# Optimization experiments

Hardware: AMD Instinct MI355X
Metric: run time of the kernel (lower is better)

Reference implementation:

```python
"""Two-layer hybrid decoder trunk (YOCO-style dual path), adaLN-conditioned.

Layer 0 (mixer A): pre-RMSNorm + adaLN -> short gated convolution
    y = W_out( B * conv_w3( C * (W_in x) ) ), with a causal depthwise width-3 conv,
    followed by a squared-ReLU MLP sub-layer.
Shared K/V: computed once from the residual stream after the last A layer
    (RMSNorm + adaLN shift/scale -> one combined projection that yields the K/V of
    all three NSA branches; compressed keys/values come from an MLP over
    overlapping blocks; keys get per-head RMS norm).
Layer 1 (mixer B): pre-RMSNorm + adaLN -> native sparse attention with
    compressed-block, gathered top-k selected-block and sliding-window branches,
    combined by learned sigmoid gates, then a squared-ReLU MLP sub-layer.
Every sub-layer: x <- x + gate(c) * f(rmsnorm(x) * (1 + scale(c)) + shift(c)).
No positional encoding (NoPE); everything is causal.

Inputs: x (BATCH, SEQ, D_MODEL), c (BATCH, D_MODEL), plus parameters.
Output: (BATCH, SEQ, D_MODEL).
"""
import jax, jax.numpy as jnp
from jax import lax
import numpy as np

D_MODEL = 1024
BATCH = 8
SEQ = 2048
DEPTH = 2

N_A_LAYERS = DEPTH // 2
N_B_LAYERS = DEPTH - N_A_LAYERS
CONV_WIDTH = 3
D_FF = 4 * D_MODEL
HEAD_DIM = 64
N_HEADS = D_MODEL // HEAD_DIM
N_KV_GROUPS = 4
HEADS_PER_GROUP = N_HEADS // N_KV_GROUPS
N_BRANCH = 3
CMP_BLOCK = 32
CMP_STRIDE = 16
CMP_HIDDEN = 4 * HEAD_DIM
SEL_BLOCK = 64
N_SEL = 16
WINDOW = 512
Q_BLOCK = 64
EPS = 1e-6
NEG = -1e30
BIG = 1e30


def rms_norm(x, gain):
    xf = x.astype(jnp.float32)
    y = xf * lax.rsqrt(jnp.mean(xf * xf, axis=-1, keepdims=True) + EPS)
    return (y * gain.astype(jnp.float32)).astype(x.dtype)


def modulate(h, shift, scale):
    return h * (1 + scale[:, None, :]) + shift[:, None, :]


def masked_softmax(s, mask):
    s = jnp.where(mask, s.astype(jnp.float32), NEG)
    p = jnp.where(mask, jnp.exp(s - jnp.max(s, axis=-1, keepdims=True)), 0.0)
    return p / jnp.maximum(jnp.sum(p, axis=-1, keepdims=True), 1e-30)


def short_conv_mixer(h, w_in, conv_w, w_out):
    gate_b, gate_c, u = jnp.split(h @ w_in, 3, axis=-1)
    v = gate_c * u
    v = lax.conv_general_dilated(
        v, conv_w[:, None, :], window_strides=(1,),
        padding=[(CONV_WIDTH - 1, 0)],
        dimension_numbers=("NWC", "WIO", "NWC"),
        feature_group_count=v.shape[-1])
    return (gate_b * v) @ w_out


def squared_relu_mlp(h, w1, w2):
    return jnp.square(jax.nn.relu(h @ w1)) @ w2


def n_compressed(seq):
    return (seq - CMP_BLOCK) // CMP_STRIDE + 1


def cmp_to_sel_matrix(seq):
    n_cmp, n_sel = n_compressed(seq), seq // SEL_BLOCK
    c0 = np.arange(n_cmp)[:, None] * CMP_STRIDE
    s0 = np.arange(n_sel)[None, :] * SEL_BLOCK
    ov = np.minimum(c0 + CMP_BLOCK, s0 + SEL_BLOCK) - np.maximum(c0, s0)
    return (np.clip(ov, 0, None) / CMP_BLOCK).astype(np.float32)


def shared_kv(h, w_kv, k_gain, cmp_pe, cmp_w1, cmp_w2):
    B, S, _ = h.shape
    kv = (h @ w_kv).reshape(B, S, 2 * N_BRANCH, N_KV_GROUPS, HEAD_DIM)
    kv = kv.transpose(2, 0, 3, 1, 4)
    kc_raw, vc_raw, ks, vs, kw, vw = kv[0], kv[1], kv[2], kv[3], kv[4], kv[5]
    n_cmp = n_compressed(S)
    idx = np.arange(n_cmp)[:, None] * CMP_STRIDE + np.arange(CMP_BLOCK)[None, :]

    def compress(t, pe, w1, w2):
        blk = t[:, :, idx, :] + pe
        blk = blk.reshape(B, N_KV_GROUPS, n_cmp, CMP_BLOCK * HEAD_DIM)
        return jax.nn.gelu(blk @ w1) @ w2

    kc = rms_norm(compress(kc_raw, cmp_pe[0], cmp_w1[0], cmp_w2[0]), k_gain[0])
    vc = compress(vc_raw, cmp_pe[1], cmp_w1[1], cmp_w2[1])
    ks = rms_norm(ks, k_gain[1])
    kw = rms_norm(kw, k_gain[2])
    pad = ((0, 0), (0, 0), (WINDOW, 0), (0, 0))
    return kc, vc, ks, vs, jnp.pad(kw, pad), jnp.pad(vw, pad)


def nsa_attention(h, w_qg, q_gain, w_o, kc, vc, ks, vs, kw, vw):
    B, S, _ = h.shape
    G, Hg = N_KV_GROUPS, HEADS_PER_GROUP
    qg = h @ w_qg
    q = qg[..., :N_HEADS * HEAD_DIM].reshape(B, S, N_HEADS, HEAD_DIM)
    q = rms_norm(q, q_gain) * (HEAD_DIM ** -0.5)
    q = q.reshape(B, S, G, Hg, HEAD_DIM).transpose(0, 2, 3, 1, 4)
    gates = jax.nn.sigmoid(qg[..., N_HEADS * HEAD_DIM:].astype(jnp.float32))
    gates = gates.reshape(B, S, G, Hg, N_BRANCH).transpose(0, 2, 3, 1, 4)

    n_cmp = kc.shape[2]
    n_sel = S // SEL_BLOCK
    n_top = min(N_SEL, n_sel)
    cmp_map = jnp.asarray(cmp_to_sel_matrix(S))
    cmp_end = jnp.arange(n_cmp) * CMP_STRIDE + CMP_BLOCK - 1
    sel_ids = jnp.arange(n_sel)
    b_ix = jnp.arange(B)[:, None, None, None]
    g_ix = jnp.arange(G)[None, :, None, None]

    def query_block(s0):
        qb = lax.dynamic_slice_in_dim(q, s0, Q_BLOCK, axis=3)
        gb = lax.dynamic_slice_in_dim(gates, s0, Q_BLOCK, axis=3)
        t = s0 + jnp.arange(Q_BLOCK)
        sc = jnp.einsum("bgkqd,bgnd->bgkqn", qb, kc)
        p_cmp = masked_softmax(sc, cmp_end[None, :] <= t[:, None])
        o_cmp = jnp.einsum("bgkqn,bgnd->bgkqd", p_cmp.astype(vc.dtype), vc)
        imp = jnp.einsum("bgkqn,nj->bgqj", p_cmp, cmp_map)
        cur = t[:, None] // SEL_BLOCK
        forced = (sel_ids[None] == 0) | (sel_ids[None] == cur) | (sel_ids[None] == cur - 1)
        causal = sel_ids[None] * SEL_BLOCK <= t[:, None]
        score = jnp.where(forced, BIG, jnp.where(causal, imp, NEG))
        _, top = lax.top_k(score, n_top)
        tok = (top[..., None] * SEL_BLOCK + jnp.arange(SEL_BLOCK)).reshape(
            B, G, Q_BLOCK, n_top * SEL_BLOCK)
        k_sel = ks[b_ix, g_ix, tok]
        v_sel = vs[b_ix, g_ix, tok]
        ss = jnp.einsum("bgkqd,bgqmd->bgkqm", qb, k_sel)
        p_sel = masked_softmax(ss, (tok <= t[:, None])[:, :, None])
        o_sel = jnp.einsum("bgkqm,bgqmd->bgkqd", p_sel.astype(v_sel.dtype), v_sel)
        k_win = lax.dynamic_slice_in_dim(kw, s0, WINDOW + Q_BLOCK, axis=2)
        v_win = lax.dynamic_slice_in_dim(vw, s0, WINDOW + Q_BLOCK, axis=2)
        kpos = s0 - WINDOW + jnp.arange(WINDOW + Q_BLOCK)
        wmask = ((kpos[None] <= t[:, None]) & (kpos[None] > t[:, None] - WINDOW)
                 & (kpos[None] >= 0))
        sw = jnp.einsum("bgkqd,bgnd->bgkqn", qb, k_win)
        p_win = masked_softmax(sw, wmask)
        o_win = jnp.einsum("bgkqn,bgnd->bgkqd", p_win.astype(v_win.dtype), v_win)
        o = gb[..., 0:1] * o_cmp + gb[..., 1:2] * o_sel + gb[..., 2:3] * o_win
        return o.astype(qb.dtype)

    starts = jnp.arange(S // Q_BLOCK) * Q_BLOCK
    out = lax.map(query_block, starts)
    out = out.transpose(1, 0, 4, 2, 3, 5).reshape(B, S, N_HEADS * HEAD_DIM)
    return out @ w_o


def setup_inputs(seed: int = 0) -> dict:
    key = jax.random.key(seed)
    ks = jax.random.split(key, 24)
    D, G = D_MODEL, N_KV_GROUPS
    nrm = jax.random.normal
    f32 = jnp.float32
    return {
        "x": nrm(ks[0], (BATCH, SEQ, D), f32),
        "c": nrm(ks[1], (BATCH, D), f32),
        "norm_gain": 1.0 + 0.1 * nrm(ks[2], (DEPTH, 2, D), f32),
        "w_ada": 0.5 * D ** -0.5 * nrm(ks[3], (DEPTH, D, 6 * D), f32),
        "b_ada": 0.01 * nrm(ks[4], (DEPTH, 6 * D), f32),
        "w_a_in": D ** -0.5 * nrm(ks[5], (N_A_LAYERS, D, 3 * D), f32),
        "conv_w": CONV_WIDTH ** -0.5 * nrm(ks[6], (N_A_LAYERS, CONV_WIDTH, D), f32),
        "w_a_out": D ** -0.5 * nrm(ks[7], (N_A_LAYERS, D, D), f32),
        "w_qg": D ** -0.5 * nrm(ks[8], (N_B_LAYERS, D, N_HEADS * HEAD_DIM + N_BRANCH * N_HEADS), f32),
        "q_gain": 1.0 + 0.1 * nrm(ks[9], (N_B_LAYERS, HEAD_DIM), f32),
        "w_o": (N_HEADS * HEAD_DIM) ** -0.5 * nrm(ks[10], (N_B_LAYERS, N_HEADS * HEAD_DIM, D), f32),
        "kv_norm_gain": 1.0 + 0.1 * nrm(ks[11], (D,), f32),
        "w_ada_kv": 0.5 * D ** -0.5 * nrm(ks[12], (D, 2 * D), f32),
        "b_ada_kv": 0.01 * nrm(ks[13], (2 * D,), f32),
        "w_kv": D ** -0.5 * nrm(ks[14], (D, 2 * N_BRANCH * G * HEAD_DIM), f32),
        "k_gain": 1.0 + 0.1 * nrm(ks[15], (N_BRANCH, HEAD_DIM), f32),
        "cmp_pe": 0.2 * nrm(ks[16], (2, CMP_BLOCK, HEAD_DIM), f32),
        "cmp_w1": (CMP_BLOCK * HEAD_DIM) ** -0.5 * nrm(ks[17], (2, CMP_BLOCK * HEAD_DIM, CMP_HIDDEN), f32),
        "cmp_w2": CMP_HIDDEN ** -0.5 * nrm(ks[18], (2, CMP_HIDDEN, HEAD_DIM), f32),
        "w_mlp1": D ** -0.5 * nrm(ks[19], (DEPTH, D, D_FF), f32),
        "w_mlp2": D_FF ** -0.5 * nrm(ks[20], (DEPTH, D_FF, D), f32),
    }


def reference(x, c, norm_gain, w_ada, b_ada, w_a_in, conv_w, w_a_out, w_qg, q_gain, w_o,
              kv_norm_gain, w_ada_kv, b_ada_kv, w_kv, k_gain, cmp_pe, cmp_w1, cmp_w2,
              w_mlp1, w_mlp2):
    c_act = jax.nn.silu(c)
    kvs = None
    for i in range(DEPTH):
        mod = c_act @ w_ada[i] + b_ada[i]
        sh1, sc1, g1, sh2, sc2, g2 = jnp.split(mod, 6, axis=-1)
        if i == N_A_LAYERS:
            sh_kv, sc_kv = jnp.split(c_act @ w_ada_kv + b_ada_kv, 2, axis=-1)
            h_kv = modulate(rms_norm(x, kv_norm_gain), sh_kv, sc_kv)
            kvs = shared_kv(h_kv, w_kv, k_gain, cmp_pe, cmp_w1, cmp_w2)
        h = modulate(rms_norm(x, norm_gain[i, 0]), sh1, sc1)
        if i < N_A_LAYERS:
            mix = short_conv_mixer(h, w_a_in[i], conv_w[i], w_a_out[i])
        else:
            j = i - N_A_LAYERS
            mix = nsa_attention(h, w_qg[j], q_gain[j], w_o[j], *kvs)
        x = x + g1[:, None, :] * mix
        h = modulate(rms_norm(x, norm_gain[i, 1]), sh2, sc2)
        x = x + g2[:, None, :] * squared_relu_mlp(h, w_mlp1[i], w_mlp2[i])
    return x
```

## Files before the change

kernel.hip:

```cpp
#include <hip/hip_runtime.h>
#include <cstdio>
#include <cstdint>
#include <cmath>

#ifndef MK_N_LAUNCHES
#define MK_N_LAUNCHES 1
#endif
constexpr int N_PHASES = 13;

#define LAS __attribute__((address_space(3)))
typedef unsigned short bf16_t;
typedef short bf16x8 __attribute__((ext_vector_type(8)));
typedef short s16x4 __attribute__((ext_vector_type(4)));
typedef float f32x2 __attribute__((ext_vector_type(2)));
typedef float f32x4 __attribute__((ext_vector_type(4)));
typedef float f32x16 __attribute__((ext_vector_type(16)));
typedef unsigned u32x4 __attribute__((ext_vector_type(4)));
typedef unsigned u32x2 __attribute__((ext_vector_type(2)));
typedef __bf16 bf16x2_t __attribute__((ext_vector_type(2)));

constexpr int BATCH = 8, SEQ = 2048, DM = 1024, FF = 4096, M_TOK = BATCH * SEQ;
constexpr int NKVQ = 2816;
constexpr float EPS = 1e-6f;
constexpr float QSCALE = 0.125f * 1.4426950408889634f;
// ... 7 lines not shown
constexpr size_t WS_WAIN = 2 * MiB, WS_WAOUT = 8 * MiB, WS_WM1 = 10 * MiB  , WS_WM2 = 26 * MiB  , WS_WKVQ = 42 * MiB, WS_WO = 48 * MiB, WS_WC1 = 50 * MiB;
constexpr size_t WS_R = 56 * MiB;
constexpr size_t SLAB = 16 * MiB;
constexpr size_t SO_GB = 0, SO_V = 4 * MiB, SO_Y = 8 * MiB;
constexpr size_t WS_H = WS_R;
constexpr size_t SO_Q = 0, SO_KV = 4 * MiB  , SO_O = 10 * MiB, SO_GATES = 14 * MiB  , SO_KC = 14 * MiB + 512 * 1024  , SO_VC = SO_KC + 65536;
constexpr size_t WS_A1 = 184 * MiB, WS_A2 = 216 * MiB, WS_END = 248 * MiB;

constexpr int LDS_BYTES = 147456;
constexpr int NWAVES = 8;

__device__ __forceinline__ unsigned cvtpk(float lo, float hi) { f32x2 v = {lo, hi}; bf16x2_t b = __builtin_convertvector(v, bf16x2_t); return __builtin_bit_cast(unsigned, b); }
__device__ __forceinline__ float bf_lo(unsigned u) { return __builtin_bit_cast(float, u << 16); }
__device__ __forceinline__ float bf_hi(unsigned u) { return __builtin_bit_cast(float, u & 0xffff0000u); }
__device__ __forceinline__ float wave_sum(float v) {
#pragma unroll
    for (int o = 1; o < 64; o <<= 1) v += __shfl_xor(v, o);
    return v;
}
#define LDS_WAIT() asm volatile("s_waitcnt lgkmcnt(0)" ::: "memory")
#define LAUNDER(x) asm volatile("" : "+v"(x))

namespace pg8 {
constexpr int BM = 256, BK = 64, HALF = 128, HTB = HALF * BK * 2, STAGE_BYTES = 8 * HTB, NXCD = 8, WGM = 8;
__host__ __device__ __forceinline__ int lds_byte(int r, int c) { const int st = (r >> 4) * 2 + (c >> 5), rr = r & 15, cc = c & 31, ob = rr * 64 + cc * 2; return st * 1024 + (ob ^ (((ob >> 9) & 1) << 5)); }
__host__ __device__ __forceinline__ void stage_rc(int b, int& R, int& C) { const int st = b / 1024, sb = b % 1024, swz = sb ^ (((sb >> 9) & 1) << 5); R = (st >> 1) * 16 + swz / 64; C = (st & 1) * 32 + (swz % 64) / 2; }
__host__ __device__ __forceinline__ int perm32(int rho) { const int n = rho >> 4, i = rho & 15; return 8 * (i >> 2) + 4 * n + (i & 3); }

struct Unit { int pm, pn; };
struct Gemm { const bf16_t* A; const bf16_t* A2; int pn_split; const bf16_t* Bt; int M, N, K; size_t abatch; };

struct StaticOrder {
    int nM, nN, nwg, G, c, ain;
    __device__ void init(int M, int N, int G_, int c_) { nM = M / BM; nN = N / BM; nwg = nM * nN; G = G_; c = c_; ain = 0; }
    __device__ void init_ain(int G_, int c_) { init(M_TOK, 3072, G_, c_); ain = 1; }
    __device__ bool next(int i, Unit& u) const {
        if (ain) { if (i >= 3) return false; const int x = c & 7, rk = c >> 3, p = rk >> 3; u.pm = 8 * x + (rk & 7); u.pn = (i == 2) ? p : 4 + 2 * p + i; return true; }
        const long L = (long)i * G + c; if (L >= nwg) return false;
        int wgid = (int)L; { const int q = nwg / NXCD, r = nwg % NXCD, xcd = wgid % NXCD, off = wgid / NXCD; wgid = (xcd < r ? xcd * (q + 1) : r * (q + 1) + (xcd - r) * q) + off; }
        const int nig = WGM * nN, gid = wgid / nig, fm = gid * WGM, gsz = (nM - fm) < WGM ? (nM - fm) : WGM;
        u.pm = fm + ((wgid % nig) % gsz); u.pn = (wgid % nig) / gsz; return true;
    }
};

template <class Epi>
__device__ __forceinline__ void gemm_phase(LAS unsigned char* lds, const Gemm g, const StaticOrder& S, const Epi& E) {
    const int tid = threadIdx.x, wid = __builtin_amdgcn_readfirstlane(tid >> 6), lane = tid & 63, wr = wid >> 2, wc = wid & 3, fr = lane & 15, fq = lane >> 4;
    const int K = g.K, nt = K / BK;
    unsigned voffA[2], voffB[2];
#pragma unroll
    for (int i = 0; i < 2; ++i) { int R, C; stage_rc(tid * 16 + i * 8192, R, C); const int Rb = Epi::PERM ? ((R & ~31) + perm32(R & 31)) : R;
        voffA[i] = (unsigned)(R * K + C) * 2u; voffB[i] = (unsigned)(Rb * K + C) * 2u; }
    const size_t kstep = (size_t)(BK * 2);
    const size_t hstep = (size_t)HALF * K * 2;
    const size_t tstep = 2 * hstep;
    const unsigned ldsw = (unsigned)wid * 1024u;
    const int aoff = lds_byte(wr * 64 + fr, fq * 8), boff = lds_byte(wc * 32 + fr, fq * 8);
#define PG8_SA(b, h) (((b) * 2 + (h)) * HTB)
#define PG8_SB(b, h) ((4 + (b) * 2 + (h)) * HTB)
// ... 1 lines not shown
        __builtin_amdgcn_global_load_lds((const unsigned*)((const char*)(gbase) + (voff)[_i]), (LAS unsigned*)(lds + (bufoff) + ldsw + _i * 8192), 16, 0, 0); } while (0)
#define PG8_LDA(dst, b, h) do { _Pragma("unroll") for (int m = 0; m < 4; ++m) _Pragma("unroll") for (int k = 0; k < 2; ++k) dst[m][k] = *(const LAS bf16x8*)(lds + PG8_SA(b, h) + aoff + m * 2048 + k * 1024); } while (0)
#define PG8_LDB(dst, b, h) do { _Pragma("unroll") for (int n = 0; n < 2; ++n) _Pragma("unroll") for (int k = 0; k < 2; ++k) dst[n][k] = *(const LAS bf16x8*)(lds + PG8_SB(b, h) + boff + n * 2048 + k * 1024); } while (0)
#define PG8_MMA(ai, bj, At, Bt) do { __builtin_amdgcn_s_setprio(1); _Pragma("unroll") for (int m = 0; m < 4; ++m) _Pragma("unroll") for (int n = 0; n < 2; ++n) _Pragma("unroll") for (int k = 0; k < 2; ++k) \
        acc[ai][bj][m][n] = __builtin_amdgcn_mfma_f32_16x16x32_bf16(Bt[n][k], At[m][k], acc[ai][bj][m][n], 0, 0, 0); __builtin_amdgcn_s_setprio(0); } while (0)
#define PG8_WAIT_V(n) asm volatile("s_waitcnt vmcnt(" #n ")" ::: "memory")
#define PG8_WAIT_L(n) asm volatile("s_waitcnt lgkmcnt(" #n ")" ::: "memory")
#define PG8_BAR __builtin_amdgcn_s_barrier()
#define PG8_SCHED __builtin_amdgcn_sched_barrier(0)
#define PG8_ABASE(u) ((const char*)((u).pn < g.pn_split ? g.A : g.A2) + (size_t)((u).pm >> 3) * g.abatch + (size_t)((u).pm & 7) * tstep)
    Unit cur, nxt; int ui = 0;
    if (!S.next(0, cur)) return;
    f32x4 acc[2][2][4][2];
#pragma unroll
    for (int a = 0; a < 2; ++a)
#pragma unroll
        for (int b = 0; b < 2; ++b)
#pragma unroll
            for (int m = 0; m < 4; ++m)
#pragma unroll
                for (int n = 0; n < 2; ++n) acc[a][b][m][n] = (f32x4){0.f, 0.f, 0.f, 0.f};
    bf16x8 At[4][2], B0[2][2], B1[2][2];
    const char* cA = PG8_ABASE(cur); const char* cB = (const char*)g.Bt + (size_t)cur.pn * tstep;
    PG8_STAGE(PG8_SB(0, 0), cB, voffB); PG8_STAGE(PG8_SB(0, 1), cB + hstep, voffB); PG8_STAGE(PG8_SA(0, 0), cA, voffA); PG8_STAGE(PG8_SA(0, 1), cA + hstep, voffA);
    if (wr == 1) PG8_BAR;
    PG8_WAIT_V(2); PG8_BAR;
    PG8_STAGE(PG8_SB(1, 0), cB + kstep, voffB); PG8_STAGE(PG8_SA(1, 0), cA + kstep, voffA); PG8_STAGE(PG8_SB(1, 1), cB + hstep + kstep, voffB);
    PG8_WAIT_V(6); PG8_BAR;
    for (;;) {
        const bool has_next = S.next(ui + 1, nxt);
        const char* nA = has_next ? PG8_ABASE(nxt) : cA; const char* nB = has_next ? (const char*)g.Bt + (size_t)nxt.pn * tstep : cB;
        for (int t = 0; t < nt; t += 2) {
            const bool last = (t == nt - 2);
            const char* a1 = cA + (size_t)(t + 1) * kstep;
            const char* a2 = last ? nA : cA + (size_t)(t + 2) * kstep; const char* b2 = last ? nB : cB + (size_t)(t + 2) * kstep;
            const char* a3 = a2 + kstep; const char* b3 = b2 + kstep;
            PG8_LDB(B0, 0, 0); PG8_LDB(B1, 0, 1); PG8_SCHED; PG8_LDA(At, 0, 0); PG8_STAGE(PG8_SA(1, 1), a1 + hstep, voffA);
            PG8_WAIT_V(8); PG8_WAIT_L(0); PG8_BAR; PG8_MMA(0, 0, At, B0); PG8_MMA(0, 1, At, B1); PG8_BAR; PG8_SCHED;
            PG8_LDA(At, 0, 1); PG8_STAGE(PG8_SB(0, 0), b2, voffB); PG8_STAGE(PG8_SB(0, 1), b2 + hstep, voffB); PG8_STAGE(PG8_SA(0, 0), a2, voffA);
            PG8_WAIT_V(8); PG8_WAIT_L(0); PG8_BAR; PG8_MMA(1, 0, At, B0); PG8_MMA(1, 1, At, B1); PG8_BAR; PG8_SCHED;
            PG8_LDB(B0, 1, 0); PG8_LDB(B1, 1, 1); PG8_SCHED; PG8_LDA(At, 1, 0); PG8_STAGE(PG8_SA(0, 1), a2 + hstep, voffA);
            PG8_WAIT_V(8); PG8_WAIT_L(0); PG8_BAR; PG8_MMA(0, 0, At, B0); PG8_MMA(0, 1, At, B1); PG8_BAR; PG8_SCHED;
            PG8_LDA(At, 1, 1); PG8_STAGE(PG8_SB(1, 0), b3, voffB); PG8_STAGE(PG8_SB(1, 1), b3 + hstep, voffB); PG8_STAGE(PG8_SA(1, 0), a3, voffA);
            PG8_WAIT_V(8); PG8_WAIT_L(0); PG8_BAR; PG8_MMA(1, 0, At, B0); PG8_MMA(1, 1, At, B1); PG8_BAR; PG8_SCHED;
        }
        if (wr == 0) PG8_BAR;
        E(acc, cur, wr, wc, fr, fq);
        if (!has_next) break;
#pragma unroll
        for (int a = 0; a < 2; ++a)
#pragma unroll
            for (int b = 0; b < 2; ++b)
#pragma unroll
                for (int m = 0; m < 4; ++m)
#pragma unroll
                    for (int n = 0; n < 2; ++n) acc[a][b][m][n] = (f32x4){0.f, 0.f, 0.f, 0.f};
        cur = nxt; cA = nA; cB = nB; ++ui;
        if (wr == 1) PG8_BAR;
    }
    PG8_WAIT_V(0);
    PG8_BAR;
#undef PG8_SA
#undef PG8_SB
#undef PG8_STAGE
#undef PG8_LDA
#undef PG8_LDB
#undef PG8_MMA
#undef PG8_WAIT_V
#undef PG8_WAIT_L
#undef PG8_BAR
#undef PG8_SCHED
#undef PG8_ABASE
}

typedef f32x4 Acc[2][2][4][2];

struct EpiAin {
    static constexpr bool PERM = true;
    static constexpr bool HAS_PRE = false; struct Pre {};
    unsigned char* slab0;
    const float* conv_w;
    __device__ __forceinline__ void operator()(const Acc& acc, const Unit& u, int wr, int wc, int fr, int fq) const {
        const int rip0 = wr * 64 + fr;
        const int row0 = (u.pm & 7) * BM + rip0;
        unsigned char* slab = slab0 + (size_t)(u.pm >> 3) * SLAB;
        bf16_t* V = (bf16_t*)(slab + SO_V);
        if (u.pn < 4) {
            bf16_t* Y = (bf16_t*)(slab + SO_Y); bf16_t* GBH = (bf16_t*)(slab + SO_GB) + (size_t)(u.pm & 7) * 2 * DM;
            const int col0 = u.pn * BM + wc * 32 + 8 * fq;
#pragma unroll
            for (int bj = 0; bj < 2; ++bj) { const int cw = col0 + bj * HALF;
                f32x4 w0[2], w1[2], w2[2];
#pragma unroll
                for (int n = 0; n < 2; ++n) { w0[n] = *(const f32x4*)(conv_w + cw + 4 * n); w1[n] = *(const f32x4*)(conv_w + DM + cw + 4 * n); w2[n] = *(const f32x4*)(conv_w + 2 * DM + cw + 4 * n); }
#pragma unroll
                for (int ai = 0; ai < 2; ++ai)
#pragma unroll
                    for (int mp = 0; mp < 2; ++mp) {
                        u32x4 vr[2][3];
#pragma unroll
                        for (int mm = 0; mm < 2; ++mm) { const int rip = rip0 + ai * HALF + (2 * mp + mm) * 16; const bf16_t* vp = V + (size_t)(row0 + ai * HALF + (2 * mp + mm) * 16) * DM + cw;
#pragma unroll
                            for (int k = 0; k < 3; ++k) vr[mm][k] = (rip >= 2) ? *(const u32x4*)(vp - (size_t)k * DM) : (u32x4){0u, 0u, 0u, 0u}; }
                        asm volatile("" : "+v"(vr[0][0]), "+v"(vr[0][1]), "+v"(vr[0][2]), "+v"(vr[1][0]), "+v"(vr[1][1]), "+v"(vr[1][2]));
#pragma unroll
// ... 8 lines not shown
                                const f32x4 ya = g0 * (w2[0] * v0a + w1[0] * v1a + w0[0] * v2a), yb = g1 * (w2[1] * v0b + w1[1] * v1b + w0[1] * v2b);
                                w.x = cvtpk(ya[0], ya[1]); w.y = cvtpk(ya[2], ya[3]); w.z = cvtpk(yb[0], yb[1]); w.w = cvtpk(yb[2], yb[3]);
                                *(u32x4*)(Y + (size_t)(row0 + ai * HALF + m * 16) * DM + cw) = w;
                            } else {
                                w.x = cvtpk(g0[0], g0[1]); w.y = cvtpk(g0[2], g0[3]); w.z = cvtpk(g1[0], g1[1]); w.w = cvtpk(g1[2], g1[3]);
                                *(u32x4*)(GBH + (size_t)rip * DM + cw) = w;
                            } } }
            }
        } else {
            const int col0 = (u.pn - 4) * HALF + wc * 32 + 8 * fq;
#pragma unroll
            for (int ai = 0; ai < 2; ++ai)
#pragma unroll
                for (int m = 0; m < 4; ++m) { bf16_t* rowp = V + (size_t)(row0 + ai * HALF + m * 16) * DM + col0;
                    const f32x4 v0 = acc[ai][0][m][0] * acc[ai][1][m][0], v1 = acc[ai][0][m][1] * acc[ai][1][m][1];
                    u32x4 w; w.x = cvtpk(v0[0], v0[1]); w.y = cvtpk(v0[2], v0[3]); w.z = cvtpk(v1[0], v1[1]); w.w = cvtpk(v1[2], v1[3]);
                    *(u32x4*)rowp = w; }
        }
    }
};

constexpr int RES_AUX = 2;
template <int NA, int INM, int OUTM> struct EpiRes {
    static constexpr bool PERM = true;
    const void* xin; void* xout; const float* gate; int gate_stride;
    const float* gain0; const float* sc0; int sc0_stride; bf16_t* A0;
    const float* gain1; const float* sc1; int sc1_stride; bf16_t* A1;
    float* sumsq;
    const float* gain_in; const float* sc_in; int sc_in_stride;
    LAS unsigned char* lds = nullptr;
    __device__ __forceinline__ void operator()(const Acc& acc, const Unit& u, int wr, int wc, int fr, int fq) const {
        constexpr bool IN16 = INM != 0;
        const int b = u.pm >> 3;
        const int row0 = u.pm * BM + wr * 64 + fr, col0 = u.pn * BM + wc * 32 + 8 * fq;
        const size_t tbase = (size_t)u.pm * BM * DM + (size_t)u.pn * BM;
        const unsigned loff = (unsigned)((wr * 64 + fr) * DM + wc * 32 + 8 * fq);
        f32x4 gv[2][2], a0[2][2], a1[2][2], ia[2][2];
        constexpr int NH = IN16 ? 1 : 2, ROWB = IN16 ? 512 : 1024;
        const int lane_ = threadIdx.x & 63, wid_ = __builtin_amdgcn_readfirstlane(threadIdx.x >> 6);
        asm volatile("s_waitcnt vmcnt(0)\n\ts_barrier" ::: "memory");
#pragma unroll
        for (int hh = 0; hh < NH; ++hh) {
            if (hh > 0) asm volatile("s_waitcnt lgkmcnt(0)\n\ts_barrier" ::: "memory");
            if constexpr (IN16) {
                const bf16_t* gsrc = (const bf16_t*)xin + tbase + (size_t)(32 * wid_) * DM;
                const int rl_ = lane_ >> 5, cp_ = lane_ & 31;
                unsigned vo_[4];
#pragma unroll
                for (int k = 0; k < 4; ++k) vo_[k] = (unsigned)(rl_ * DM + ((cp_ ^ (((2 * k + rl_) & 7) << 2)) << 3));
#pragma unroll
                for (int i = 0; i < 16; ++i)
                    __builtin_amdgcn_global_load_lds((const unsigned*)((gsrc + (size_t)(2 * i) * DM) + vo_[i & 3]), (LAS unsigned*)(lds + (32 * wid_ + 2 * i) * 512), 16, 0, RES_AUX);
            } else {
                const float* gsrc = (const float*)xin + tbase + (size_t)(hh * HALF + 16 * wid_) * DM;
// ... 19 lines not shown
                for (int bj = 0; bj < 2; ++bj) { const size_t o = off + bj * HALF;
                    f32x4 x0, x1;
                    if constexpr (IN16) { const u32x4 w = *(const LAS u32x4*)(ldr + (ai * HALF + m * 16) * 512 + (((16 * bj + 4 * wc + fq) ^ ((fr & 7) << 2)) << 4));
                        x0 = (f32x4){bf_lo(w.x), bf_hi(w.x), bf_lo(w.y), bf_hi(w.y)}; x1 = (f32x4){bf_lo(w.z), bf_hi(w.z), bf_lo(w.w), bf_hi(w.w)}; }
                    else { const int c0_ = 32 * bj + 8 * wc + 2 * fq; x0 = *(const LAS f32x4*)(ldr + (m * 16) * 1024 + ((c0_ ^ fr) << 4)); x1 = *(const LAS f32x4*)(ldr + (m * 16) * 1024 + (((c0_ + 1) ^ fr) << 4)); }
                    if (INM == 2) { x0 = x0 * ia[bj][0]; x1 = x1 * ia[bj][1]; }
                    x0 = x0 + gv[bj][0] * acc[ai][bj][m][0]; x1 = x1 + gv[bj][1] * acc[ai][bj][m][1];
                    if (OUTM == 0) {
                        f32x4 s0 = x0, s1 = x1;
#pragma unroll
                        for (int e = 0; e < 4; ++e) { auto rr = __builtin_amdgcn_permlane16_swap(__float_as_uint(s0[e]), __float_as_uint(s1[e]), false, false);
                            rr = __builtin_amdgcn_permlane32_swap(rr[0], rr[1], false, false); s0[e] = __uint_as_float(rr[0]); s1[e] = __uint_as_float(rr[1]); }
                        const int adj0 = -4 * fq, adj1 = 16 - 4 * fq;
                        *(f32x4*)(((float*)xout + o) + (loff + adj0)) = s0; *(f32x4*)(((float*)xout + o) + (loff + adj1)) = s1; }
                    if (NA >= 1) { ss += ((x0[0] * x0[0] + x0[1] * x0[1]) + (x0[2] * x0[2] + x0[3] * x0[3])) + ((x1[0] * x1[0] + x1[1] * x1[1]) + (x1[2] * x1[2] + x1[3] * x1[3]));
                        const f32x4 t0 = x0 * a0[bj][0], t1 = x1 * a0[bj][1]; u32x4 w; w.x = cvtpk(t0[0], t0[1]); w.y = cvtpk(t0[2], t0[3]); w.z = cvtpk(t1[0], t1[1]); w.w = cvtpk(t1[2], t1[3]); *(u32x4*)((A0 + o) + loff) = w; }
                    if (NA >= 2) { const f32x4 t0 = x0 * a1[bj][0], t1 = x1 * a1[bj][1]; u32x4 w; w.x = cvtpk(t0[0], t0[1]); w.y = cvtpk(t0[2], t0[3]); w.z = cvtpk(t1[0], t1[1]); w.w = cvtpk(t1[2], t1[3]); *(u32x4*)((A1 + o) + loff) = w; } }
                if (NA >= 1) { ss += __shfl_xor(ss, 16); ss += __shfl_xor(ss, 32); if (fq == 0) unsafeAtomicAdd(sumsq + row, ss); } }
        }
    }
};

struct EpiMlp1 {
    static constexpr bool PERM = true;
    bf16_t* H; const float* bias; const float* sumsq;
    __device__ __forceinline__ void operator()(const Acc& acc, const Unit& u, int wr, int wc, int fr, int fq) const {
        const int b = u.pm >> 3;
        const int row0 = u.pm * BM + wr * 64 + fr, col0 = u.pn * BM + wc * 32 + 8 * fq;
        f32x4 bv[2][2];
#pragma unroll
        for (int bj = 0; bj < 2; ++bj)
#pragma unroll
            for (int n = 0; n < 2; ++n) bv[bj][n] = *(const f32x4*)(bias + (size_t)b * FF + col0 + bj * HALF + 4 * n);
        float ssv[8];
#pragma unroll
        for (int q = 0; q < 8; ++q) ssv[q] = sumsq[row0 + (q >> 2) * HALF + (q & 3) * 16];
        asm volatile("" : "+v"(ssv[0]), "+v"(ssv[1]), "+v"(ssv[2]), "+v"(ssv[3]), "+v"(ssv[4]), "+v"(ssv[5]), "+v"(ssv[6]), "+v"(ssv[7]));
#pragma unroll
        for (int ai = 0; ai < 2; ++ai)
#pragma unroll
            for (int m = 0; m < 4; ++m) { const int row = row0 + ai * HALF + m * 16; const float rs = rsqrtf(ssv[ai * 4 + m] * (1.0f / DM) + EPS);
                bf16_t* rowp = H + (size_t)row * FF + col0;
#pragma unroll
                for (int bj = 0; bj < 2; ++bj) { f32x4 v0 = acc[ai][bj][m][0] * rs + bv[bj][0], v1 = acc[ai][bj][m][1] * rs + bv[bj][1];
#pragma unroll
                    for (int e = 0; e < 4; ++e) { const float r0 = fmaxf(v0[e], 0.f), r1 = fmaxf(v1[e], 0.f); v0[e] = r0 * r0; v1[e] = r1 * r1; }
                    u32x4 w; w.x = cvtpk(v0[0], v0[1]); w.y = cvtpk(v0[2], v0[3]); w.z = cvtpk(v1[0], v1[1]); w.w = cvtpk(v1[2], v1[3]);
                    *(u32x4*)(rowp + bj * HALF) = w; } }
    }
};

struct EpiKVQ {
    static constexpr bool PERM = true;
    unsigned char* slab0; const float* bias; const float* sumsq; const float* k_gain; const float* q_gain;
    __device__ __forceinline__ void operator()(const Acc& acc, const Unit& u, int wr, int wc, int fr, int fq) const {
        const int b = u.pm >> 3, pn = u.pn;
        const int row0 = u.pm * BM + wr * 64 + fr;
        unsigned char* slab = slab0 + (size_t)b * SLAB;
        bf16_t* KV = (bf16_t*)(slab + SO_KV); bf16_t* Q = (bf16_t*)(slab + SO_Q); float* gates = (float*)(slab + SO_GATES);
        f32x4 bv[2][2];
#pragma unroll
        for (int bj = 0; bj < 2; ++bj)
#pragma unroll
            for (int n = 0; n < 2; ++n) bv[bj][n] = *(const f32x4*)(bias + (size_t)b * NKVQ + pn * BM + bj * HALF + wc * 32 + 8 * fq + 4 * n);
        float ssv[8];
#pragma unroll
        for (int q = 0; q < 8; ++q) ssv[q] = sumsq[row0 + (q >> 2) * HALF + (q & 3) * 16];
        asm volatile("" : "+v"(ssv[0]), "+v"(ssv[1]), "+v"(ssv[2]), "+v"(ssv[3]), "+v"(ssv[4]), "+v"(ssv[5]), "+v"(ssv[6]), "+v"(ssv[7]));
        if (pn == 10) {
            if (wc < 2) {
#pragma unroll
                for (int ai = 0; ai < 2; ++ai)
#pragma unroll
                    for (int m = 0; m < 4; ++m) { const int row = row0 + ai * HALF + m * 16; const float rs = rsqrtf(ssv[ai * 4 + m] * (1.0f / DM) + EPS);
#pragma unroll
                        for (int n = 0; n < 2; ++n) { const int c = wc * 32 + 8 * fq + 4 * n;
                            if (c < 48) { const f32x4 v = acc[ai][0][m][n] * rs + bv[0][n]; f32x4 o;
#pragma unroll
                                for (int e = 0; e < 4; ++e) o[e] = 1.0f / (1.0f + __expf(-v[e]));
                                *(f32x4*)(gates + (size_t)(row & (SEQ - 1)) * 48 + c) = o; } } }
            }
            return;
        }
        const bool is_q = pn >= 6;
        const bool do_norm = is_q || pn == 2 || pn == 4;
        f32x4 gn[2][2];
        { const float* gp = is_q ? q_gain : (k_gain + (pn == 2 ? 64 : 128)); const float sc = is_q ? QSCALE : 1.0f;
#pragma unroll
          for (int bj = 0; bj < 2; ++bj)
#pragma unroll
// ... 607 lines not shown
}

__device__ __forceinline__ void p1_norm_row2(const Args& a, int m0, int lane) {
    const int b = m0 >> 11;
    const float* mod0 = (const float*)(a.ws + WS_MOD0) + (size_t)b * 6144;
    const f32x4* xr = (const f32x4*)(a.x + (size_t)m0 * DM) + lane;
    f32x4 v[2][4]; float s0 = 0.f, s1 = 0.f;
#pragma unroll
    for (int j = 0; j < 4; ++j) { v[0][j] = __builtin_nontemporal_load(xr + 64 * j); v[1][j] = __builtin_nontemporal_load(xr + 256 + 64 * j); }
#pragma unroll
    for (int j = 0; j < 4; ++j) { s0 += (v[0][j][0] * v[0][j][0] + v[0][j][1] * v[0][j][1]) + (v[0][j][2] * v[0][j][2] + v[0][j][3] * v[0][j][3]);
                                  s1 += (v[1][j][0] * v[1][j][0] + v[1][j][1] * v[1][j][1]) + (v[1][j][2] * v[1][j][2] + v[1][j][3] * v[1][j][3]); }
#pragma unroll
    for (int o = 1; o < 64; o <<= 1) { s0 += __shfl_xor(s0, o); s1 += __shfl_xor(s1, o); }
    const float r0 = rsqrtf(s0 * (1.0f / DM) + EPS), r1 = rsqrtf(s1 * (1.0f / DM) + EPS);
    u32x2* o8 = (u32x2*)((bf16_t*)(a.ws + WS_A2) + (size_t)m0 * DM) + lane;
#pragma unroll
    for (int j = 0; j < 4; ++j) { const int col = 4 * lane + 256 * j;
        const f32x4 gn = *(const f32x4*)(a.norm_gain + col), sh = *(const f32x4*)(mod0 + col), sc = *(const f32x4*)(mod0 + 1024 + col) + 1.0f;
        const f32x4 h0 = (v[0][j] * r0 * gn) * sc + sh, h1 = (v[1][j] * r1 * gn) * sc + sh;
        u32x2 w; w.x = cvtpk(h0[0], h0[1]); w.y = cvtpk(h0[2], h0[3]); o8[64 * j] = w;
        w.x = cvtpk(h1[0], h1[1]); w.y = cvtpk(h1[2], h1[3]); o8[256 + 64 * j] = w; }
}
__device__ __forceinline__ void p1_bias_task(const bf16_t* Wt, int n0, const float* shift, int shift_stride, float* bias, int bias_stride, int lane) {
    const int r = lane & 15, kq = lane >> 4;
    const bf16_t* wp = Wt + (size_t)(n0 + r) * DM + 8 * kq;
    const float* sp = shift + (size_t)(r & 7) * shift_stride + 8 * kq;
    f32x4 acc = (f32x4){0.f, 0.f, 0.f, 0.f};
#pragma unroll 8
    for (int k0 = 0; k0 < DM; k0 += 32) {
        const bf16x8 bf = *(const bf16x8*)(wp + k0);
        const f32x4 s0 = *(const f32x4*)(sp + k0), s1 = *(const f32x4*)(sp + k0 + 4);
        u32x4 aw; aw.x = cvtpk(s0[0], s0[1]); aw.y = cvtpk(s0[2], s0[3]); aw.z = cvtpk(s1[0], s1[1]); aw.w = cvtpk(s1[2], s1[3]);
        if (r >= 8) aw = (u32x4){0u, 0u, 0u, 0u};
        acc = __builtin_amdgcn_mfma_f32_16x16x32_bf16(__builtin_bit_cast(bf16x8, aw), bf, acc, 0, 0, 0);
    }
    if (kq < 2) {
#pragma unroll
        for (int e = 0; e < 4; ++e) bias[(size_t)(4 * kq + e) * bias_stride + n0 + r] = acc[e];
    }
}
__device__ __forceinline__ void p1_pebias(const Args& a, int idx, int lane) {
    const int kv = idx >> 8;
    const bf16_t* wrow = (const bf16_t*)(a.ws + WS_WC1) + (size_t)idx * 2048;
    const float* pe = a.cmp_pe + (size_t)kv * 2048;
    float d = 0.f;
// ... 139 lines not shown
    unsigned char* ws = args.ws;
    const int lo = args.ph_lo, hi = args.ph_hi;
    volatile LAS unsigned* MISC = (volatile LAS unsigned*)(lds + LDS_BYTES - 256);
    if (tid < 8) MISC[tid] = 0u;
    __syncthreads();
    XcdBarrier bar; bar.bar = (unsigned*)(ws + WS_BAR); bar.x = 0; bar.st = MISC;
    if (hi - lo > 1) bar = xcd_barrier_post((unsigned*)(ws + WS_BAR), MISC);
#define IN(k) (lo <= (k) && (k) < hi)
#define SEAM(k) do { if (IN(k) && IN((k) + 1)) xcd_barrier(bar); } while (0)
#define LSEAM(k) do { if (IN(k) && IN((k) + 1)) { if (local_ok) xcd_local_barrier(bar); else xcd_barrier(bar); } } while (0)
    bool local_ok = false;
    float* MOD0 = (float*)(ws + WS_MOD0); float* MOD1 = (float*)(ws + WS_MOD1); float* MODKV = (float*)(ws + WS_MODKV);
    float* SS1 = (float*)(ws + WS_SS1); float* SS2 = (float*)(ws + WS_SS2); float* SS3 = (float*)(ws + WS_SS3);
    bf16_t* A1 = (bf16_t*)(ws + WS_A1); bf16_t* A2 = (bf16_t*)(ws + WS_A2);
    bf16_t* HB = (bf16_t*)(ws + WS_H);

    if (IN(0)) {
        p0_mods(args, lds, vcu, G);
        LAS float* scr = (LAS float*)(lds + wave * 16384);
        for (int it = gw; it < TI_TOTAL; it += NGW) p0_item(args, it, scr, lane);
    }
    SEAM(0);
    if (IN(1)) {
        for (int m = gw; m < M_TOK / 2; m += NGW) p1_norm_row2(args, 2 * m, lane);
        for (int it = gw; it < (2 * FF + NKVQ) / 16 + 512; it += NGW) {
            const int n = it * 16;
            if (n < FF) p1_bias_task((const bf16_t*)(ws + WS_WM1), n, MOD0 + 3072, 6144, (float*)(ws + WS_BM1L0), FF, lane);
            else if (n < 2 * FF) p1_bias_task((const bf16_t*)(ws + WS_WM1) + (size_t)FF * DM, n - FF, MOD1 + 3072, 6144, (float*)(ws + WS_BM1L1), FF, lane);
            else if (n < 2 * FF + 1536) p1_bias_task((const bf16_t*)(ws + WS_WKVQ), n - 2 * FF, MODKV, 2048, (float*)(ws + WS_BKVQ), NKVQ, lane);
            else if (n < 2 * FF + NKVQ) p1_bias_task((const bf16_t*)(ws + WS_WKVQ), n - 2 * FF, MOD1, 6144, (float*)(ws + WS_BKVQ), NKVQ, lane);
            else p1_pebias(args, it - (2 * FF + NKVQ) / 16, lane);
        }
    }
    SEAM(1);
    if (hi - lo > 1 && lo <= 1) {
        local_ok = MISC[3] != 0u;
        if (local_ok) { const int x = (int)MISC[4], rk = (int)MISC[2]; vcu = x * 32 + rk; cid = rk * 8 + x; }
    }
    if (IN(2)) {
        pg8::Gemm g{A2, A2, 1 << 30, (const bf16_t*)(ws + WS_WAIN), M_TOK, 3072, DM, (size_t)SEQ * DM * 2}; pg8::StaticOrder S; S.init_ain(G, cid);
        pg8::EpiAin E{ws + WS_R, args.conv_w};
        pg8::gemm_phase(lds, g, S, E);
    }
    LSEAM(2);
    if (IN(4)) {
        pg8::Gemm g{(const bf16_t*)(ws + WS_R + SO_Y), (const bf16_t*)(ws + WS_R + SO_Y), 1 << 30, (const bf16_t*)(ws + WS_WAOUT), M_TOK, DM, DM, SLAB}; pg8::StaticOrder S; S.init(M_TOK, DM, G, cid);
        { pg8::Unit fu; for (int i = 0; S.next(i, fu); ++i) p4_fixup(args, fu.pm); asm volatile("s_waitcnt vmcnt(0)" ::: "memory"); __syncthreads(); }
        pg8::EpiRes<1, 0, 2> E{args.x, nullptr, MOD0 + 2048, 6144, args.norm_gain + 1024, MOD0 + 4096, 6144, A1, nullptr, nullptr, 0, nullptr, SS1, nullptr, nullptr, 0, lds};
        pg8::gemm_phase(lds, g, S, E);
    }
    LSEAM(4);
    if (IN(5)) {
        pg8::Gemm g{A1, A1, 1 << 30, (const bf16_t*)(ws + WS_WM1), M_TOK, FF, DM, (size_t)SEQ * DM * 2}; pg8::StaticOrder S; S.init(M_TOK, FF, G, cid);
        pg8::EpiMlp1 E{HB, (const float*)(ws + WS_BM1L0), SS1};
        pg8::gemm_phase(lds, g, S, E);
    }
    LSEAM(5);
    if (IN(6)) {
        pg8::Gemm g{HB, HB, 1 << 30, (const bf16_t*)(ws + WS_WM2), M_TOK, DM, FF, (size_t)SEQ * FF * 2}; pg8::StaticOrder S; S.init(M_TOK, DM, G, cid);
        pg8::EpiRes<2, 2, 2> E{A1, nullptr, MOD0 + 5120, 6144, args.kv_norm_gain, MODKV + 1024, 2048, A1, args.norm_gain + 2048, MOD1 + 1024, 6144, A2, SS2, args.norm_gain + 1024, MOD0 + 4096, 6144, lds};
        pg8::gemm_phase(lds, g, S, E);
    }
    LSEAM(6);
    if (IN(7)) {
        pg8::Gemm g{A1, A2, 6, (const bf16_t*)(ws + WS_WKVQ), M_TOK, NKVQ, DM, (size_t)SEQ * DM * 2}; pg8::StaticOrder S; S.init(M_TOK, NKVQ, G, cid);
        pg8::EpiKVQ E{ws + WS_R, (const float*)(ws + WS_BKVQ), SS2, args.k_gain, args.q_gain};
        pg8::gemm_phase(lds, g, S, E);
    }
    LSEAM(7);
    if (IN(8)) { for (int v = vcu; v < 256; v += G) { const int rk = v & 31; p8_unit(args, ((rk >> 4) << 7) | ((((v >> 5) << 2) | ((rk >> 2) & 3)) << 2) | (rk & 3), lds); } __syncthreads(); }
    LSEAM(8);
    if (IN(9)) {
        for (int v = vcu; v < 256; v += G) { const int bgp = v >> 3, s = v & 7;
            for (int i = 0; i < 4; ++i) { const int qb = (i == 0) ? s : (i == 1) ? 15 - s : (i == 2) ? 16 + s : 31 - s;
                att::attn_unit(bgp >> 2, bgp & 3, qb, ws + WS_R + (size_t)(bgp >> 2) * SLAB, lds); } }
    }
    LSEAM(9);
    if (IN(10)) {
        pg8::Gemm g{(const bf16_t*)(ws + WS_R + SO_O), (const bf16_t*)(ws + WS_R + SO_O), 1 << 30, (const bf16_t*)(ws + WS_WO), M_TOK, DM, DM, SLAB}; pg8::StaticOrder S; S.init(M_TOK, DM, G, cid);
        pg8::EpiRes<1, 2, 2> E{A2, nullptr, MOD1 + 2048, 6144, args.norm_gain + 3072, MOD1 + 4096, 6144, A1, nullptr, nullptr, 0, nullptr, SS3, args.norm_gain + 2048, MOD1 + 1024, 6144, lds};
        pg8::gemm_phase(lds, g, S, E);
    }
    LSEAM(10);
    if (IN(11)) {
        pg8::Gemm g{A1, A1, 1 << 30, (const bf16_t*)(ws + WS_WM1) + (size_t)FF * DM, M_TOK, FF, DM, (size_t)SEQ * DM * 2}; pg8::StaticOrder S; S.init(M_TOK, FF, G, cid);
        pg8::EpiMlp1 E{HB, (const float*)(ws + WS_BM1L1), SS3};
        pg8::gemm_phase(lds, g, S, E);
    }
    LSEAM(11);
    if (IN(12)) {
        pg8::Gemm g{HB, HB, 1 << 30, (const bf16_t*)(ws + WS_WM2) + (size_t)DM * FF, M_TOK, DM, FF, (size_t)SEQ * FF * 2}; pg8::StaticOrder S; S.init(M_TOK, DM, G, cid);
        pg8::EpiRes<0, 2, 0> E{A1, args.out, MOD1 + 5120, 6144, nullptr, nullptr, 0, nullptr, nullptr, nullptr, 0, nullptr, nullptr, args.norm_gain + 3072, MOD1 + 4096, 6144, lds};
        pg8::gemm_phase(lds, g, S, E);
    }
#undef IN
#undef SEAM
}

extern "C" void kernel_launch(void* const* d_in, const int* in_sizes, int n_in, void* d_out, int out_size, void* d_ws, size_t ws_size, hipStream_t stream) {
    static int grid = 0;
    if (grid == 0) {
        if (n_in != 21 || in_sizes[0] != M_TOK * DM || out_size != M_TOK * DM || ws_size < WS_END) { fprintf(stderr, "kernel_launch: unexpected shapes (n_in %d, in0 %d, out %d, ws %zu); nothing launched\n", n_in, n_in > 0 ? in_sizes[0] : -1, out_size, ws_size); grid = -1; return; }
        int dev = 0, cus = 0, per_cu = 0;
        if (hipGetDevice(&dev) != hipSuccess || hipDeviceGetAttribute(&cus, hipDeviceAttributeMultiprocessorCount, dev) != hipSuccess) { grid = -1; return; }
        if (hipFuncSetAttribute((const void*)yoco_fwd, hipFuncAttributeMaxDynamicSharedMemorySize, LDS_BYTES) != hipSuccess) { fprintf(stderr, "kernel_launch: hipFuncSetAttribute failed\n"); grid = -1; return; }
        if (hipOccupancyMaxActiveBlocksPerMultiprocessor(&per_cu, (const void*)yoco_fwd, NWAVES * 64, LDS_BYTES) != hipSuccess || per_cu < 1) { fprintf(stderr, "kernel_launch: occupancy query says %d blocks per CU\n", per_cu); per_cu = 1; }
        (void)hipGetLastError();
        grid = cus;
        if (grid != 256) { fprintf(stderr, "kernel_launch: this build deals the w_a_in tiles to exactly 256 workgroups (device has %d CUs); nothing launched\n", cus); grid = -1; return; }
// ... 19 lines not shown
```

Before: 961.7 us.

## Prefetch epilogue bias/sumsq vectors into LDS and stream phase-1 norm via async loads

In the persistent GEMM, wave 0 now issues async global-to-LDS loads of the next tile's per-row sumsq and per-column bias vectors, double-buffered, before the mainloop. The MLP1 and KVQ epilogues then read these vectors from LDS instead of global memory, which is meant to take scattered global reads off the epilogue's critical path. Separately, the phase-1 RMSNorm+modulate pass now has each wave handle 8 rows and stream x through a double-buffered LDS staging area with global_load_lds, so loads overlap compute. The change adds LDS footprint above 128 KiB and relies on the existing barriers to order the async vector loads ahead of the epilogue reads.

```diff
diff --git a/kernel.hip b/kernel.hip
--- a/kernel.hip
+++ b/kernel.hip
@@ -53,7 +53,7 @@
 #define LAUNDER(x) asm volatile("" : "+v"(x))
 
 namespace pg8 {
-constexpr int BM = 256, BK = 64, HALF = 128, HTB = HALF * BK * 2, STAGE_BYTES = 8 * HTB, NXCD = 8, WGM = 8;
+constexpr int BM = 256, BK = 64, HALF = 128, HTB = HALF * BK * 2, STAGE_BYTES = 8 * HTB, NXCD = 8, WGM = 8, VEC_LDS = 131072;
 __host__ __device__ __forceinline__ int lds_byte(int r, int c) { const int st = (r >> 4) * 2 + (c >> 5), rr = r & 15, cc = c & 31, ob = rr * 64 + cc * 2; return st * 1024 + (ob ^ (((ob >> 9) & 1) << 5)); }
 __host__ __device__ __forceinline__ void stage_rc(int b, int& R, int& C) { const int st = b / 1024, sb = b % 1024, swz = sb ^ (((sb >> 9) & 1) << 5); R = (st >> 1) * 16 + swz / 64; C = (st & 1) * 32 + (swz % 64) / 2; }
 __host__ __device__ __forceinline__ int perm32(int rho) { const int n = rho >> 4, i = rho & 15; return 8 * (i >> 2) + 4 * n + (i & 3); }
@@ -63,9 +63,9 @@
 
 struct StaticOrder {
     int nM, nN, nwg, G, c, ain;
-    __device__ void init(int M, int N, int G_, int c_) { nM = M / BM; nN = N / BM; nwg = nM * nN; G = G_; c = c_; ain = 0; }
-    __device__ void init_ain(int G_, int c_) { init(M_TOK, 3072, G_, c_); ain = 1; }
-    __device__ bool next(int i, Unit& u) const {
+    __device__ __forceinline__ void init(int M, int N, int G_, int c_) { nM = M / BM; nN = N / BM; nwg = nM * nN; G = G_; c = c_; ain = 0; }
+    __device__ __forceinline__ void init_ain(int G_, int c_) { init(M_TOK, 3072, G_, c_); ain = 1; }
+    __device__ __forceinline__ bool next(int i, Unit& u) const {
         if (ain) { if (i >= 3) return false; const int x = c & 7, rk = c >> 3, p = rk >> 3; u.pm = 8 * x + (rk & 7); u.pn = (i == 2) ? p : 4 + 2 * p + i; return true; }
         const long L = (long)i * G + c; if (L >= nwg) return false;
         int wgid = (int)L; { const int q = nwg / NXCD, r = nwg % NXCD, xcd = wgid % NXCD, off = wgid / NXCD; wgid = (xcd < r ? xcd * (q + 1) : r * (q + 1) + (xcd - r) * q) + off; }
@@ -113,6 +113,10 @@
                 for (int n = 0; n < 2; ++n) acc[a][b][m][n] = (f32x4){0.f, 0.f, 0.f, 0.f};
     bf16x8 At[4][2], B0[2][2], B1[2][2];
     const char* cA = PG8_ABASE(cur); const char* cB = (const char*)g.Bt + (size_t)cur.pn * tstep;
+#define PG8_VEC(u, slot) do { if (Epi::HAS_VEC && wid == 0) { \
+        __builtin_amdgcn_global_load_lds((const unsigned*)(E.vec_rows(u) + 4 * lane), (LAS unsigned*)(lds + VEC_LDS + (slot) * 2048), 16, 0, 0); \
+        __builtin_amdgcn_global_load_lds((const unsigned*)(E.vec_cols(u) + 4 * lane), (LAS unsigned*)(lds + VEC_LDS + (slot) * 2048 + 1024), 16, 0, 0); } } while (0)
+    PG8_VEC(cur, 0);
     PG8_STAGE(PG8_SB(0, 0), cB, voffB); PG8_STAGE(PG8_SB(0, 1), cB + hstep, voffB); PG8_STAGE(PG8_SA(0, 0), cA, voffA); PG8_STAGE(PG8_SA(0, 1), cA + hstep, voffA);
     if (wr == 1) PG8_BAR;
     PG8_WAIT_V(2); PG8_BAR;
@@ -136,8 +140,9 @@
             PG8_WAIT_V(8); PG8_WAIT_L(0); PG8_BAR; PG8_MMA(1, 0, At, B0); PG8_MMA(1, 1, At, B1); PG8_BAR; PG8_SCHED;
         }
         if (wr == 0) PG8_BAR;
-        E(acc, cur, wr, wc, fr, fq);
+        E(acc, cur, wr, wc, fr, fq, ui & 1);
         if (!has_next) break;
+        PG8_VEC(nxt, (ui + 1) & 1);
 #pragma unroll
         for (int a = 0; a < 2; ++a)
 #pragma unroll
@@ -162,16 +167,18 @@
 #undef PG8_BAR
 #undef PG8_SCHED
 #undef PG8_ABASE
+#undef PG8_VEC
 }
 
 typedef f32x4 Acc[2][2][4][2];
 
 struct EpiAin {
-    static constexpr bool PERM = true;
+    static constexpr bool PERM = true, HAS_VEC = false;
+    __device__ __forceinline__ const float* vec_rows(const Unit&) const { return nullptr; } __device__ __forceinline__ const float* vec_cols(const Unit&) const { return nullptr; }
     static constexpr bool HAS_PRE = false; struct Pre {};
     unsigned char* slab0;
     const float* conv_w;
-    __device__ __forceinline__ void operator()(const Acc& acc, const Unit& u, int wr, int wc, int fr, int fq) const {
+    __device__ __forceinline__ void operator()(const Acc& acc, const Unit& u, int wr, int wc, int fr, int fq, int vslot) const {
         const int rip0 = wr * 64 + fr;
         const int row0 = (u.pm & 7) * BM + rip0;
         unsigned char* slab = slab0 + (size_t)(u.pm >> 3) * SLAB;
@@ -226,14 +233,15 @@
 
 constexpr int RES_AUX = 2;
 template <int NA, int INM, int OUTM> struct EpiRes {
-    static constexpr bool PERM = true;
+    static constexpr bool PERM = true, HAS_VEC = false;
+    __device__ __forceinline__ const float* vec_rows(const Unit&) const { return nullptr; } __device__ __forceinline__ const float* vec_cols(const Unit&) const { return nullptr; }
     const void* xin; void* xout; const float* gate; int gate_stride;
     const float* gain0; const float* sc0; int sc0_stride; bf16_t* A0;
     const float* gain1; const float* sc1; int sc1_stride; bf16_t* A1;
     float* sumsq;
     const float* gain_in; const float* sc_in; int sc_in_stride;
     LAS unsigned char* lds = nullptr;
-    __device__ __forceinline__ void operator()(const Acc& acc, const Unit& u, int wr, int wc, int fr, int fq) const {
+    __device__ __forceinline__ void operator()(const Acc& acc, const Unit& u, int wr, int wc, int fr, int fq, int vslot) const {
         constexpr bool IN16 = INM != 0;
         const int b = u.pm >> 3;
         const int row0 = u.pm * BM + wr * 64 + fr, col0 = u.pn * BM + wc * 32 + 8 * fq;
@@ -299,19 +307,21 @@
 };
 
 struct EpiMlp1 {
-    static constexpr bool PERM = true;
-    bf16_t* H; const float* bias; const float* sumsq;
-    __device__ __forceinline__ void operator()(const Acc& acc, const Unit& u, int wr, int wc, int fr, int fq) const {
-        const int b = u.pm >> 3;
+    static constexpr bool PERM = true, HAS_VEC = true;
+    bf16_t* H; const float* bias; const float* sumsq; LAS unsigned char* lds;
+    __device__ __forceinline__ const float* vec_rows(const Unit& u) const { return sumsq + (size_t)u.pm * BM; }
+    __device__ __forceinline__ const float* vec_cols(const Unit& u) const { return bias + (size_t)(u.pm >> 3) * FF + (size_t)u.pn * BM; }
+    __device__ __forceinline__ void operator()(const Acc& acc, const Unit& u, int wr, int wc, int fr, int fq, int vslot) const {
         const int row0 = u.pm * BM + wr * 64 + fr, col0 = u.pn * BM + wc * 32 + 8 * fq;
+        const LAS float* lv = (const LAS float*)(lds + VEC_LDS + vslot * 2048);
         f32x4 bv[2][2];
 #pragma unroll
         for (int bj = 0; bj < 2; ++bj)
 #pragma unroll
-            for (int n = 0; n < 2; ++n) bv[bj][n] = *(const f32x4*)(bias + (size_t)b * FF + col0 + bj * HALF + 4 * n);
+            for (int n = 0; n < 2; ++n) bv[bj][n] = *(const LAS f32x4*)(lv + 256 + bj * HALF + wc * 32 + 8 * fq + 4 * n);
         float ssv[8];
 #pragma unroll
-        for (int q = 0; q < 8; ++q) ssv[q] = sumsq[row0 + (q >> 2) * HALF + (q & 3) * 16];
+        for (int q = 0; q < 8; ++q) ssv[q] = lv[wr * 64 + fr + (q >> 2) * HALF + (q & 3) * 16];
         asm volatile("" : "+v"(ssv[0]), "+v"(ssv[1]), "+v"(ssv[2]), "+v"(ssv[3]), "+v"(ssv[4]), "+v"(ssv[5]), "+v"(ssv[6]), "+v"(ssv[7]));
 #pragma unroll
         for (int ai = 0; ai < 2; ++ai)
@@ -328,21 +338,24 @@
 };
 
 struct EpiKVQ {
-    static constexpr bool PERM = true;
-    unsigned char* slab0; const float* bias; const float* sumsq; const float* k_gain; const float* q_gain;
-    __device__ __forceinline__ void operator()(const Acc& acc, const Unit& u, int wr, int wc, int fr, int fq) const {
+    static constexpr bool PERM = true, HAS_VEC = true;
+    unsigned char* slab0; const float* bias; const float* sumsq; const float* k_gain; const float* q_gain; LAS unsigned char* lds;
+    __device__ __forceinline__ const float* vec_rows(const Unit& u) const { return sumsq + (size_t)u.pm * BM; }
+    __device__ __forceinline__ const float* vec_cols(const Unit& u) const { return bias + (size_t)(u.pm >> 3) * NKVQ + (size_t)u.pn * BM; }
+    __device__ __forceinline__ void operator()(const Acc& acc, const Unit& u, int wr, int wc, int fr, int fq, int vslot) const {
         const int b = u.pm >> 3, pn = u.pn;
         const int row0 = u.pm * BM + wr * 64 + fr;
         unsigned char* slab = slab0 + (size_t)b * SLAB;
         bf16_t* KV = (bf16_t*)(slab + SO_KV); bf16_t* Q = (bf16_t*)(slab + SO_Q); float* gates = (float*)(slab + SO_GATES);
+        const LAS float* lv = (const LAS float*)(lds + VEC_LDS + vslot * 2048);
         f32x4 bv[2][2];
 #pragma unroll
         for (int bj = 0; bj < 2; ++bj)
 #pragma unroll
-            for (int n = 0; n < 2; ++n) bv[bj][n] = *(const f32x4*)(bias + (size_t)b * NKVQ + pn * BM + bj * HALF + wc * 32 + 8 * fq + 4 * n);
+            for (int n = 0; n < 2; ++n) bv[bj][n] = *(const LAS f32x4*)(lv + 256 + bj * HALF + wc * 32 + 8 * fq + 4 * n);
         float ssv[8];
 #pragma unroll
-        for (int q = 0; q < 8; ++q) ssv[q] = sumsq[row0 + (q >> 2) * HALF + (q & 3) * 16];
+        for (int q = 0; q < 8; ++q) ssv[q] = lv[wr * 64 + fr + (q >> 2) * HALF + (q & 3) * 16];
         asm volatile("" : "+v"(ssv[0]), "+v"(ssv[1]), "+v"(ssv[2]), "+v"(ssv[3]), "+v"(ssv[4]), "+v"(ssv[5]), "+v"(ssv[6]), "+v"(ssv[7]));
         if (pn == 10) {
             if (wc < 2) {
@@ -996,6 +1009,42 @@
         u32x2 w; w.x = cvtpk(h0[0], h0[1]); w.y = cvtpk(h0[2], h0[3]); o8[64 * j] = w;
         w.x = cvtpk(h1[0], h1[1]); w.y = cvtpk(h1[2], h1[3]); o8[256 + 64 * j] = w; }
 }
+__device__ __forceinline__ void p1_norm_stream(const Args& a, int wv, LAS unsigned char* wbuf, int lane) {
+    const int mbase = 8 * wv, b = mbase >> 11;
+    const float* mod0 = (const float*)(a.ws + WS_MOD0) + (size_t)b * 6144;
+    const float* xb = a.x + (size_t)mbase * DM + 4 * lane;
+#define P1_ISSUE(it_) do { _Pragma("unroll") for (int j = 0; j < 8; ++j) \
+        __builtin_amdgcn_global_load_lds((const unsigned*)(xb + (size_t)(2 * (it_)) * DM + j * 256), (LAS unsigned*)(wbuf + ((it_) & 1) * 8192 + j * 1024), 16, 0, 2); } while (0)
+    asm volatile("s_waitcnt lgkmcnt(0)" ::: "memory");
+    P1_ISSUE(0);
+    f32x4 ga[4], sh[4];
+#pragma unroll
+    for (int j = 0; j < 4; ++j) { const int col = 4 * lane + 256 * j;
+        ga[j] = *(const f32x4*)(a.norm_gain + col) * (*(const f32x4*)(mod0 + 1024 + col) + 1.0f); sh[j] = *(const f32x4*)(mod0 + col); }
+    asm volatile("" : "+v"(ga[0]), "+v"(ga[1]), "+v"(ga[2]), "+v"(ga[3]), "+v"(sh[0]), "+v"(sh[1]), "+v"(sh[2]), "+v"(sh[3]));
+#pragma unroll
+    for (int it = 0; it < 4; ++it) {
+        if (it + 1 < 4) { asm volatile("s_waitcnt lgkmcnt(0)" ::: "memory"); P1_ISSUE(it + 1); asm volatile("s_waitcnt vmcnt(8)" ::: "memory"); }
+        else asm volatile("s_waitcnt vmcnt(0)" ::: "memory");
+        const LAS unsigned char* bp = wbuf + (it & 1) * 8192 + lane * 16;
+        f32x4 v[2][4]; float s0 = 0.f, s1 = 0.f;
+#pragma unroll
+        for (int j = 0; j < 4; ++j) { v[0][j] = *(const LAS f32x4*)(bp + j * 1024); v[1][j] = *(const LAS f32x4*)(bp + (4 + j) * 1024); }
+#pragma unroll
+        for (int j = 0; j < 4; ++j) { s0 += (v[0][j][0] * v[0][j][0] + v[0][j][1] * v[0][j][1]) + (v[0][j][2] * v[0][j][2] + v[0][j][3] * v[0][j][3]);
+                                      s1 += (v[1][j][0] * v[1][j][0] + v[1][j][1] * v[1][j][1]) + (v[1][j][2] * v[1][j][2] + v[1][j][3] * v[1][j][3]); }
+#pragma unroll
+        for (int o = 1; o < 64; o <<= 1) { s0 += __shfl_xor(s0, o); s1 += __shfl_xor(s1, o); }
+        const float r0 = rsqrtf(s0 * (1.0f / DM) + EPS), r1 = rsqrtf(s1 * (1.0f / DM) + EPS);
+        u32x2* o8 = (u32x2*)((bf16_t*)(a.ws + WS_A2) + (size_t)(mbase + 2 * it) * DM) + lane;
+#pragma unroll
+        for (int j = 0; j < 4; ++j) {
+            const f32x4 h0 = (v[0][j] * r0) * ga[j] + sh[j], h1 = (v[1][j] * r1) * ga[j] + sh[j];
+            u32x2 w; w.x = cvtpk(h0[0], h0[1]); w.y = cvtpk(h0[2], h0[3]); o8[64 * j] = w;
+            w.x = cvtpk(h1[0], h1[1]); w.y = cvtpk(h1[2], h1[3]); o8[256 + 64 * j] = w; }
+    }
+#undef P1_ISSUE
+}
 __device__ __forceinline__ void p1_bias_task(const bf16_t* Wt, int n0, const float* shift, int shift_stride, float* bias, int bias_stride, int lane) {
     const int r = lane & 15, kq = lane >> 4;
     const bf16_t* wp = Wt + (size_t)(n0 + r) * DM + 8 * kq;
@@ -1181,7 +1230,8 @@
     }
     SEAM(0);
     if (IN(1)) {
-        for (int m = gw; m < M_TOK / 2; m += NGW) p1_norm_row2(args, 2 * m, lane);
+        for (int wv = gw; wv < M_TOK / 8; wv += NGW) p1_norm_stream(args, wv, lds + wave * 16384, lane);
+        asm volatile("s_waitcnt vmcnt(0) lgkmcnt(0)" ::: "memory");
         for (int it = gw; it < (2 * FF + NKVQ) / 16 + 512; it += NGW) {
             const int n = it * 16;
             if (n < FF) p1_bias_task((const bf16_t*)(ws + WS_WM1), n, MOD0 + 3072, 6144, (float*)(ws + WS_BM1L0), FF, lane);
@@ -1211,7 +1261,7 @@
     LSEAM(4);
     if (IN(5)) {
         pg8::Gemm g{A1, A1, 1 << 30, (const bf16_t*)(ws + WS_WM1), M_TOK, FF, DM, (size_t)SEQ * DM * 2}; pg8::StaticOrder S; S.init(M_TOK, FF, G, cid);
-        pg8::EpiMlp1 E{HB, (const float*)(ws + WS_BM1L0), SS1};
+        pg8::EpiMlp1 E{HB, (const float*)(ws + WS_BM1L0), SS1, lds};
         pg8::gemm_phase(lds, g, S, E);
     }
     LSEAM(5);
@@ -1223,7 +1273,7 @@
     LSEAM(6);
     if (IN(7)) {
         pg8::Gemm g{A1, A2, 6, (const bf16_t*)(ws + WS_WKVQ), M_TOK, NKVQ, DM, (size_t)SEQ * DM * 2}; pg8::StaticOrder S; S.init(M_TOK, NKVQ, G, cid);
-        pg8::EpiKVQ E{ws + WS_R, (const float*)(ws + WS_BKVQ), SS2, args.k_gain, args.q_gain};
+        pg8::EpiKVQ E{ws + WS_R, (const float*)(ws + WS_BKVQ), SS2, args.k_gain, args.q_gain, lds};
         pg8::gemm_phase(lds, g, S, E);
     }
     LSEAM(7);
@@ -1243,7 +1293,7 @@
     LSEAM(10);
     if (IN(11)) {
         pg8::Gemm g{A1, A1, 1 << 30, (const bf16_t*)(ws + WS_WM1) + (size_t)FF * DM, M_TOK, FF, DM, (size_t)SEQ * DM * 2}; pg8::StaticOrder S; S.init(M_TOK, FF, G, cid);
-        pg8::EpiMlp1 E{HB, (const float*)(ws + WS_BM1L1), SS3};
+        pg8::EpiMlp1 E{HB, (const float*)(ws + WS_BM1L1), SS3, lds};
         pg8::gemm_phase(lds, g, S, E);
     }
     LSEAM(11);
```

Result: no change. 959.6 us (-0.2%).
